# Kernel optimization log

Hardware: AMD Instinct MI355X
Metric: run time of the kernel (lower is better)

Reference implementation:

```python
import jax, jax.numpy as jnp
from jax import lax

D_MODEL = 2048
BATCH = 1
SEQ = 16384
DEPTH = 1
DEC_BATCH = 32
DEC_SEQ = 4
PAST_LEN = 16384

POOL_WIDTH = D_MODEL // 2
POOL_WINDOWS = (2, 4, 8, 16)
POOL_GROUP = POOL_WIDTH // len(POOL_WINDOWS)
POOL_STATE = max(POOL_WINDOWS) - 1
HEAD_DIM = 128
N_HEADS = (D_MODEL - POOL_WIDTH) // HEAD_DIM
ATTN_WIDTH = N_HEADS * HEAD_DIM
DILATIONS = ((128, 1), (512, 4), (2048, 16))
MAX_WINDOW = 2048
Q_BLOCK = 128
ROPE_THETA = 10000.0
N_MEM = 256
MEM_HEADS = 4
MEM_HEAD_DIM = 128
MEM_WIDTH = MEM_HEADS * MEM_HEAD_DIM
D_FF = 5632
CONV_WIDTH = 3
EPS = 1e-6
NEG_INF = -1e30
IN_WIDTH = POOL_WIDTH + 3 * ATTN_WIDTH


def _rms_norm(x, gain):
    xf = x.astype(jnp.float32)
    y = xf * lax.rsqrt(jnp.mean(xf * xf, axis=-1, keepdims=True) + EPS)
    return (y * gain.astype(jnp.float32)).astype(x.dtype)


def _rope(x, pos):
    half = HEAD_DIM // 2
    inv = 1.0 / (ROPE_THETA ** (jnp.arange(half, dtype=jnp.float32) * (2.0 / HEAD_DIM)))
    ang = pos.astype(jnp.float32)[:, None] * inv[None, :]
    cos = jnp.cos(ang)[None, :, None, :]
    sin = jnp.sin(ang)[None, :, None, :]
    xf = x.astype(jnp.float32)
    x1, x2 = xf[..., :half], xf[..., half:]
    return jnp.concatenate([x1 * cos - x2 * sin, x1 * sin + x2 * cos], axis=-1).astype(x.dtype)


def _multi_scale_pool(u_ext, pos, w_pool, pool_scale):
    t = pos.shape[0]
    prefix = u_ext.shape[1] - t
    uf = u_ext.astype(jnp.float32)
    cs = jnp.concatenate([jnp.zeros_like(uf[:, :1]), jnp.cumsum(uf, axis=1)], axis=1)
    end = cs[:, prefix + 1:]
    u_t = uf[:, prefix:]
    outs = []
    for g, w in enumerate(POOL_WINDOWS):
        sl = slice(g * POOL_GROUP, (g + 1) * POOL_GROUP)
        start = cs[:, prefix + 1 - w: prefix + 1 - w + t, sl]
        cnt = jnp.minimum(pos + 1, w).astype(jnp.float32)[None, :, None]
        diff = (end[..., sl] - start) / cnt - u_t[..., sl]
        outs.append(jnp.einsum("btc,cd->btd", diff, w_pool[g].astype(jnp.float32)))
    y = jnp.concatenate(outs, axis=-1) * pool_scale.astype(jnp.float32)
    return y.astype(u_ext.dtype)


def _dilated_block(q, qpos, qidx, k_ext, v_ext):
    scale = HEAD_DIM ** -0.5
    outs, lses = [], []
    for window, dil in DILATIONS:
        dist = dil * jnp.arange(window // dil + 1)
        valid = (qpos[:, None] - dist[None, :]) >= 0
        idx = jnp.maximum(qidx[:, None] - dist[None, :], 0)
        kg = jnp.take(k_ext, idx, axis=1)
        vg = jnp.take(v_ext, idx, axis=1)
        s = jnp.einsum("bthd,btkhd->bthk", q, kg, preferred_element_type=jnp.float32) * scale
        s = jnp.where(valid[None, :, None, :], s, NEG_INF)
        m = jnp.max(s, axis=-1, keepdims=True)
        e = jnp.exp(s - m)
        den = jnp.sum(e, axis=-1)
        o = jnp.einsum("bthk,btkhd->bthd", e, vg.astype(jnp.float32)) / den[..., None]
        outs.append(o)
        lses.append(m[..., 0] + jnp.log(den))
    w = jax.nn.softmax(jnp.stack(lses, axis=0), axis=0)
    out = jnp.sum(w[..., None] * jnp.stack(outs, axis=0), axis=0)
    return out.astype(q.dtype)


def _dilated_attention(q, pos, k_ext, v_ext):
    t = q.shape[1]
    prefix = k_ext.shape[1] - t
    qidx = prefix + jnp.arange(t)
    if t % Q_BLOCK == 0 and t > Q_BLOCK:
        def blk(b):
            s0 = b * Q_BLOCK
            return _dilated_block(lax.dynamic_slice_in_dim(q, s0, Q_BLOCK, 1),
                                  lax.dynamic_slice_in_dim(pos, s0, Q_BLOCK, 0),
                                  lax.dynamic_slice_in_dim(qidx, s0, Q_BLOCK, 0),
                                  k_ext, v_ext)
        o = lax.map(blk, jnp.arange(t // Q_BLOCK))
        return jnp.moveaxis(o, 0, 1).reshape(q.shape)
    return _dilated_block(q, pos, qidx, k_ext, v_ext)


def _memory_kv(mem, norm_src, w_k, w_v, k_norm):
    b, n = mem.shape[:2]
    m = _rms_norm(mem, norm_src)
    k = _rms_norm((m @ w_k).reshape(b, n, MEM_HEADS, MEM_HEAD_DIM), k_norm)
    v = (m @ w_v).reshape(b, n, MEM_HEADS, MEM_HEAD_DIM)
    return k, v


def _memory_attention(h, mem_k, mem_v, w_q, q_norm, w_o):
    b, t = h.shape[:2]
    q = _rms_norm((h @ w_q).reshape(b, t, MEM_HEADS, MEM_HEAD_DIM), q_norm)
    s = jnp.einsum("bthd,bmhd->bhtm", q, mem_k, preferred_element_type=jnp.float32) * (MEM_HEAD_DIM ** -0.5)
    p = jax.nn.softmax(s, axis=-1)
    o = jnp.einsum("bhtm,bmhd->bthd", p, mem_v.astype(jnp.float32))
    return o.reshape(b, t, MEM_WIDTH).astype(h.dtype) @ w_o


def _conv_ffn(h, conv_prev, w_gate, w_up, conv_w, conv_b, w_down):
    t = h.shape[1]
    g = h @ w_gate
    up = h @ w_up
    g_ext = jnp.concatenate([conv_prev, g], axis=1)
    c = conv_b + sum(g_ext[:, j:j + t] * conv_w[j] for j in range(CONV_WIDTH))
    y = (jax.nn.silu(c) * up) @ w_down
    return y, g_ext[:, -(CONV_WIDTH - 1):]


def _layer(x, pos, pool_prev, k_prev, v_prev, mem_k, mem_v, conv_prev, p):
    b, t = x.shape[:2]
    h = _rms_norm(x, p["norm_mix"])
    proj = h @ p["w_in"]
    u = proj[..., :POOL_WIDTH]
    q = proj[..., POOL_WIDTH:POOL_WIDTH + ATTN_WIDTH].reshape(b, t, N_HEADS, HEAD_DIM)
    k = proj[..., POOL_WIDTH + ATTN_WIDTH:POOL_WIDTH + 2 * ATTN_WIDTH].reshape(b, t, N_HEADS, HEAD_DIM)
    v = proj[..., POOL_WIDTH + 2 * ATTN_WIDTH:].reshape(b, t, N_HEADS, HEAD_DIM)
    q = _rope(_rms_norm(q, p["q_norm"]), pos)
    k = _rope(_rms_norm(k, p["k_norm"]), pos)
    u_ext = jnp.concatenate([pool_prev, u], axis=1)
    pool_out = _multi_scale_pool(u_ext, pos, p["w_pool"], p["pool_scale"])
    attn_out = _dilated_attention(q, pos, jnp.concatenate([k_prev, k], axis=1),
                                  jnp.concatenate([v_prev, v], axis=1))
    mixed = jnp.concatenate([pool_out, attn_out.reshape(b, t, ATTN_WIDTH)], axis=-1)
    x = x + mixed @ p["w_out"]
    x = x + _memory_attention(_rms_norm(x, p["norm_mem"]), mem_k, mem_v,
                              p["w_mem_q"], p["mem_q_norm"], p["w_mem_o"])
    f, conv_state = _conv_ffn(_rms_norm(x, p["norm_ffn"]), conv_prev, p["w_gate"], p["w_up"],
                              p["conv_w"], p["conv_b"], p["w_down"])
    x = x + f
    return x, u_ext[:, -POOL_STATE:], k, v, conv_state


def setup_inputs(seed: int = 0) -> dict:
    key = jax.random.key(seed)
    ks = iter(jax.random.split(key, 40))
    f32 = jnp.float32

    def nrm(shape, scale):
        return jax.random.normal(next(ks), shape, f32) * scale

    def gain(shape):
        return 1.0 + nrm(shape, 0.02)

    win_buf = min(MAX_WINDOW, PAST_LEN)
    return {
        "x_prompt": nrm((BATCH, SEQ, D_MODEL), 1.0),
        "x_sample": nrm((DEC_BATCH, DEC_SEQ, D_MODEL), 1.0),
        "state_pool": nrm((DEPTH, DEC_BATCH, POOL_STATE, POOL_WIDTH), 1.0),
        "cache_win_k": nrm((DEPTH, DEC_BATCH, win_buf, N_HEADS, HEAD_DIM), 1.0),
        "cache_win_v": nrm((DEPTH, DEC_BATCH, win_buf, N_HEADS, HEAD_DIM), 1.0),
        "cache_mem_k": nrm((DEPTH, DEC_BATCH, N_MEM, MEM_HEADS, MEM_HEAD_DIM), 1.0),
        "cache_mem_v": nrm((DEPTH, DEC_BATCH, N_MEM, MEM_HEADS, MEM_HEAD_DIM), 1.0),
        "state_conv": nrm((DEPTH, DEC_BATCH, CONV_WIDTH - 1, D_FF), 1.0),
        "mem_prompt": nrm((BATCH, N_MEM, D_MODEL), 1.0),
        "norm_mix": gain((DEPTH, D_MODEL)),
        "w_in": nrm((DEPTH, D_MODEL, IN_WIDTH), D_MODEL ** -0.5),
        "q_norm": gain((DEPTH, HEAD_DIM)),
        "k_norm": gain((DEPTH, HEAD_DIM)),
        "w_pool": nrm((DEPTH, len(POOL_WINDOWS), POOL_GROUP, POOL_GROUP), POOL_GROUP ** -0.5),
        "pool_scale": gain((DEPTH, POOL_WIDTH)),
        "w_out": nrm((DEPTH, D_MODEL, D_MODEL), D_MODEL ** -0.5),
        "norm_mem": gain((DEPTH, D_MODEL)),
        "norm_mem_src": gain((DEPTH, D_MODEL)),
        "w_mem_q": nrm((DEPTH, D_MODEL, MEM_WIDTH), D_MODEL ** -0.5),
        "w_mem_k": nrm((DEPTH, D_MODEL, MEM_WIDTH), D_MODEL ** -0.5),
        "w_mem_v": nrm((DEPTH, D_MODEL, MEM_WIDTH), D_MODEL ** -0.5),
        "mem_q_norm": gain((DEPTH, MEM_HEAD_DIM)),
        "mem_k_norm": gain((DEPTH, MEM_HEAD_DIM)),
        "w_mem_o": nrm((DEPTH, MEM_WIDTH, D_MODEL), MEM_WIDTH ** -0.5),
        "norm_ffn": gain((DEPTH, D_MODEL)),
        "w_gate": nrm((DEPTH, D_MODEL, D_FF), D_MODEL ** -0.5),
        "w_up": nrm((DEPTH, D_MODEL, D_FF), D_MODEL ** -0.5),
        "conv_w": nrm((DEPTH, CONV_WIDTH, D_FF), CONV_WIDTH ** -0.5),
        "conv_b": nrm((DEPTH, D_FF), 0.02),
        "w_down": nrm((DEPTH, D_FF, D_MODEL), D_FF ** -0.5),
    }


def reference(x_prompt, x_sample, state_pool, cache_win_k, cache_win_v, cache_mem_k, cache_mem_v,
              state_conv, mem_prompt, norm_mix, w_in, q_norm, k_norm, w_pool, pool_scale, w_out,
              norm_mem, norm_mem_src, w_mem_q, w_mem_k, w_mem_v, mem_q_norm, mem_k_norm, w_mem_o,
              norm_ffn, w_gate, w_up, conv_w, conv_b, w_down):
    bp, tp = x_prompt.shape[:2]
    ts = x_sample.shape[1]
    pos_p = jnp.arange(tp)
    pos_s = PAST_LEN + jnp.arange(ts)
    keep_p = min(MAX_WINDOW, tp)
    dt = x_prompt.dtype
    xp, xs = x_prompt, x_sample
    p_pool, p_k, p_v, p_mk, p_mv, p_conv = [], [], [], [], [], []
    s_pool, s_k, s_v, s_conv = [], [], [], []
    for l in range(DEPTH):
        prm = {
            "norm_mix": norm_mix[l], "w_in": w_in[l], "q_norm": q_norm[l], "k_norm": k_norm[l],
            "w_pool": w_pool[l], "pool_scale": pool_scale[l], "w_out": w_out[l],
            "norm_mem": norm_mem[l], "w_mem_q": w_mem_q[l], "mem_q_norm": mem_q_norm[l],
            "w_mem_o": w_mem_o[l], "norm_ffn": norm_ffn[l], "w_gate": w_gate[l], "w_up": w_up[l],
            "conv_w": conv_w[l], "conv_b": conv_b[l], "w_down": w_down[l],
        }
        mk, mv = _memory_kv(mem_prompt, norm_mem_src[l], w_mem_k[l], w_mem_v[l], mem_k_norm[l])
        xp, pool_st, kp, vp, conv_st = _layer(
            xp, pos_p,
            jnp.zeros((bp, POOL_STATE, POOL_WIDTH), dt),
            jnp.zeros((bp, MAX_WINDOW, N_HEADS, HEAD_DIM), dt),
            jnp.zeros((bp, MAX_WINDOW, N_HEADS, HEAD_DIM), dt),
            mk, mv,
            jnp.zeros((bp, CONV_WIDTH - 1, D_FF), dt), prm)
        p_pool.append(pool_st); p_k.append(kp[:, -keep_p:]); p_v.append(vp[:, -keep_p:])
        p_mk.append(mk); p_mv.append(mv); p_conv.append(conv_st)
        xs, pool_st_s, ks_new, vs_new, conv_st_s = _layer(
            xs, pos_s, state_pool[l], cache_win_k[l], cache_win_v[l],
            cache_mem_k[l], cache_mem_v[l], state_conv[l], prm)
        s_pool.append(pool_st_s); s_k.append(ks_new); s_v.append(vs_new); s_conv.append(conv_st_s)
    return (xp, xs,
            jnp.stack(p_pool), jnp.stack(p_k), jnp.stack(p_v), jnp.stack(p_mk), jnp.stack(p_mv), jnp.stack(p_conv),
            jnp.stack(s_pool), jnp.stack(s_k), jnp.stack(s_v), jnp.stack(s_conv))
```

## Files before the change

kernel.hip:

```cpp
#include <hip/hip_runtime.h>
#include <hip/hip_cooperative_groups.h>
#include <cstdio>
#include <cstdint>
namespace cg = cooperative_groups;

#ifndef MK_COOP
#define MK_COOP 1
#endif
#ifndef PHMASK
#define PHMASK 0x3fff
#endif

#define LAS __attribute__((address_space(3)))
typedef unsigned short bf16_t;
typedef short bf16x8 __attribute__((ext_vector_type(8)));
typedef float f32x4 __attribute__((ext_vector_type(4)));
typedef float f32x16 __attribute__((ext_vector_type(16)));
typedef unsigned u32x4 __attribute__((ext_vector_type(4)));
typedef unsigned u32x2 __attribute__((ext_vector_type(2)));
typedef short s16x4 __attribute__((ext_vector_type(4)));
typedef float f32x2_t __attribute__((ext_vector_type(2)));
typedef __bf16 bf16x2_t __attribute__((ext_vector_type(2)));

constexpr int T = 16384, D = 2048, NS = 128, MR = T + NS, MP = 16640;
// ... 565 lines not shown
        for (int r = 0; r < 16; ++r) sacc[r] = 0.f;
#pragma unroll
        for (int s = 0; s < 8; ++s) sacc = __builtin_amdgcn_mfma_f32_32x32x16_bf16(kc[s], *(const LAS bf16x8*)(ql + s * 32), sacc, 0, 0, 0);
        if (PIPE && kb + 1 < nkb) {
            kp_ += kstep_;
#pragma unroll
            for (int s = 0; s < 8; ++s) kc[s] = *(const bf16x8*)(kp_ + 16 * s);
        }
        if (MASK && (kb == 0 || kb == nkb - 1 || p0 + d * kb * 32 < 0)) {
#pragma unroll
            for (int r = 0; r < 16; ++r) { const int kk = kb * 32 + crow(r, hf); const int j = 128 + qi - kk; const bool ok = (j >= 0) && (j <= 128) && (p0 + d * kk >= 0); sacc[r] = ok ? sacc[r] : -INFINITY; }
        }
        float mx = sacc[0];
#pragma unroll
        for (int r = 1; r < 16; ++r) mx = fmaxf(mx, sacc[r]);
        mx = fmaxf(mx, __shfl_xor(mx, 32));
        const float mn = fmaxf(m, mx * scale_log2), alpha = __builtin_amdgcn_exp2f(m - mn); m = mn;
        float ls = 0.f;
#pragma unroll
        for (int r = 0; r < 16; ++r) { const float p = __builtin_amdgcn_exp2f(__builtin_fmaf(sacc[r], scale_log2, -mn)); ls += p; sacc[r] = p; }
        l = l * alpha + ls;
        if (__builtin_amdgcn_ballot_w64(alpha != 1.f) != 0ull) {
#pragma unroll
            for (int mb = 0; mb < 4; ++mb)
#pragma unroll
                for (int r = 0; r < 16; ++r) o[mb][r] *= alpha;
        }
        bf16x8 pf[2];
#pragma unroll
        for (int st = 0; st < 2; ++st) { u32x4 w; w.x = pk2(sacc[8 * st + 0], sacc[8 * st + 1]); w.y = pk2(sacc[8 * st + 2], sacc[8 * st + 3]); w.z = pk2(sacc[8 * st + 4], sacc[8 * st + 5]); w.w = pk2(sacc[8 * st + 6], sacc[8 * st + 7]);
            pf[st] = __builtin_bit_cast(bf16x8, w); }
#pragma unroll
        for (int j = 0; j < 8; ++j) { const int id = lane + 64 * j; *(LAS bf16x8*)(vl + (id >> 4) * VP + (id & 15) * 16) = vc[j]; }
        if (PIPE && kb + 1 < nkb) {
            vp_ += vstep_;
#pragma unroll
            for (int j = 0; j < 8; ++j) vc[j] = *(const bf16x8*)(vp_ + j * vj_);
        }
        LDS_WAIT();
        {
            const LAS unsigned char* trb = vl + (4 * hf + ((lane & 15) >> 2)) * VP + ((lane >> 4) & 1) * 32 + 8 * (lane & 3);
#pragma unroll
            for (int mb = 0; mb < 4; ++mb)
#pragma unroll
                for (int st = 0; st < 2; ++st) {
                    const s16x4 lo = __builtin_amdgcn_ds_read_tr16_b64_v4i16((LAS s16x4*)(trb + (16 * st) * VP + 64 * mb));
                    const s16x4 hi = __builtin_amdgcn_ds_read_tr16_b64_v4i16((LAS s16x4*)(trb + (16 * st + 8) * VP + 64 * mb));
                    const bf16x8 a = __builtin_shufflevector(lo, hi, 0, 1, 2, 3, 4, 5, 6, 7);
                    o[mb] = __builtin_amdgcn_mfma_f32_32x32x16_bf16(a, pf[st], o[mb], 0, 0, 0); } }
        LDS_WAIT();
    }
    l += __shfl_xor(l, 32);
    const float inv = 1.f / l;
    if (qi < nq) {
        bf16_t* orow = obase + (size_t)qi * opitch;
#pragma unroll
        for (int mb = 0; mb < 4; ++mb)
#pragma unroll
            for (int g4 = 0; g4 < 4; ++g4) { u32x2 w; w.x = pk2(o[mb][4 * g4] * inv, o[mb][4 * g4 + 1] * inv); w.y = pk2(o[mb][4 * g4 + 2] * inv, o[mb][4 * g4 + 3] * inv);
                *(u32x2*)(orow + 32 * mb + 8 * g4 + 4 * hf) = w; }
        if (lsebase && hf == 0) lsebase[(size_t)qi * lsepitch] = m * 0.6931471805599453f + logf(l);
    }
}

template <int W>
__device__ __forceinline__ void pool_strip(const bf16_t* proj, bf16_t* diff, int r0, int c0) {
    u32x4 raw[W + 7];
#pragma unroll
    for (int i = 0; i < W + 7; ++i) { const int t = r0 - (W - 1) + i; raw[i] = (u32x4){0u, 0u, 0u, 0u}; if (t >= 0) raw[i] = *(const u32x4*)(proj + (size_t)t * INW + c0); }
    float s[8];
#pragma unroll
    for (int e = 0; e < 8; ++e) s[e] = 0.f;
#pragma unroll
    for (int i = 0; i < W - 1; ++i) { float f[8]; unpack8(raw[i], f);
#pragma unroll
        for (int e = 0; e < 8; ++e) s[e] += f[e]; }
#pragma unroll
    for (int i = 0; i < 8; ++i) { float f[8], fo[8], dv[8]; unpack8(raw[W - 1 + i], f); unpack8(raw[i], fo);
        const int row = r0 + i; const float inv = 1.f / (float)(row + 1 < W ? row + 1 : W);
#pragma unroll
        for (int e = 0; e < 8; ++e) { s[e] += f[e]; dv[e] = s[e] * inv - f[e]; s[e] -= fo[e]; }
        *(u32x4*)(diff + (size_t)row * 1024 + c0) = pack8(dv); }
}
__device__ __forceinline__ void mem_att_unit_lds(const LAS unsigned char* kl, const LAS unsigned char* vl2, const bf16_t* qbase, const float* qgain, const float* qssq, float scale_log2, bf16_t* obase, int lane) {
    const int qi = lane & 31, hf = lane >> 5;
    const bf16_t* qrow = qbase + (size_t)qi * MEMW;
    bf16x8 qf[8];
#pragma unroll
    for (int s = 0; s < 8; ++s) qf[s] = *(const bf16x8*)(qrow + 16 * s + 8 * hf);
    {   const f32x4 q0 = *(const f32x4*)(qssq + qi * 8), q1 = *(const f32x4*)(qssq + qi * 8 + 4);
        const float r1 = rsqrtf(((q0.x + q0.y) + (q0.z + q0.w) + (q1.x + q1.y) + (q1.z + q1.w)) * (1.f / D) + EPS);
        float ss = 0.f;
#pragma unroll
        for (int s = 0; s < 8; ++s) { float f[8]; unpack8(__builtin_bit_cast(u32x4, qf[s]), f);
#pragma unroll
            for (int e = 0; e < 8; ++e) { const float t = f[e] * r1; ss += t * t; } }
        ss += __shfl_xor(ss, 32);
        const float r = rsqrtf(ss * (1.f / HD) + EPS) * r1;
#pragma unroll
        for (int s = 0; s < 8; ++s) { float f[8]; unpack8(__builtin_bit_cast(u32x4, qf[s]), f);
#pragma unroll
            for (int e = 0; e < 8; ++e) f[e] = f[e] * r * qgain[16 * s + 8 * hf + e];
            qf[s] = __builtin_bit_cast(bf16x8, pack8(f)); } }
    f32x16 o[4];
#pragma unroll
    for (int mb = 0; mb < 4; ++mb)
#pragma unroll
        for (int r = 0; r < 16; ++r) o[mb][r] = 0.f;
    float m = -1e30f, l = 0.f;
    const LAS unsigned char* kp = kl + qi * VP + hf * 16;
    const LAS unsigned char* trb = vl2 + (4 * hf + ((lane & 15) >> 2)) * VP + ((lane >> 4) & 1) * 32 + 8 * (lane & 3);
#pragma unroll 2
    for (int kb = 0; kb < 8; ++kb) {
        f32x16 sacc;
#pragma unroll
        for (int r = 0; r < 16; ++r) sacc[r] = 0.f;
#pragma unroll
        for (int s = 0; s < 8; ++s) sacc = __builtin_amdgcn_mfma_f32_32x32x16_bf16(*(const LAS bf16x8*)(kp + kb * 32 * VP + s * 32), qf[s], sacc, 0, 0, 0);
        float mx = sacc[0];
#pragma unroll
        for (int r = 1; r < 16; ++r) mx = fmaxf(mx, sacc[r]);
        mx = fmaxf(mx, __shfl_xor(mx, 32));
        const float mn = fmaxf(m, mx * scale_log2), alpha = __builtin_amdgcn_exp2f(m - mn); m = mn;
        float ls = 0.f;
#pragma unroll
        for (int r = 0; r < 16; ++r) { const float p = __builtin_amdgcn_exp2f(__builtin_fmaf(sacc[r], scale_log2, -mn)); ls += p; sacc[r] = p; }
        l = l * alpha + ls;
        if (__builtin_amdgcn_ballot_w64(alpha != 1.f) != 0ull) {
#pragma unroll
            for (int mb = 0; mb < 4; ++mb)
#pragma unroll
                for (int r = 0; r < 16; ++r) o[mb][r] *= alpha;
        }
        bf16x8 pf[2];
#pragma unroll
        for (int st = 0; st < 2; ++st) { u32x4 w; w.x = pk2(sacc[8 * st + 0], sacc[8 * st + 1]); w.y = pk2(sacc[8 * st + 2], sacc[8 * st + 3]); w.z = pk2(sacc[8 * st + 4], sacc[8 * st + 5]); w.w = pk2(sacc[8 * st + 6], sacc[8 * st + 7]);
            pf[st] = __builtin_bit_cast(bf16x8, w); }
#pragma unroll
        for (int mb = 0; mb < 4; ++mb)
#pragma unroll
            for (int st = 0; st < 2; ++st) {
                const s16x4 lo = __builtin_amdgcn_ds_read_tr16_b64_v4i16((LAS s16x4*)(trb + (kb * 32 + 16 * st) * VP + 64 * mb));
                const s16x4 hi = __builtin_amdgcn_ds_read_tr16_b64_v4i16((LAS s16x4*)(trb + (kb * 32 + 16 * st + 8) * VP + 64 * mb));
                const bf16x8 a = __builtin_shufflevector(lo, hi, 0, 1, 2, 3, 4, 5, 6, 7);
                o[mb] = __builtin_amdgcn_mfma_f32_32x32x16_bf16(a, pf[st], o[mb], 0, 0, 0); }
    }
    l += __shfl_xor(l, 32);
    const float inv = 1.f / l;
    bf16_t* orow = obase + (size_t)qi * MEMW;
#pragma unroll
    for (int mb = 0; mb < 4; ++mb)
#pragma unroll
        for (int g4 = 0; g4 < 4; ++g4) { u32x2 w; w.x = pk2(o[mb][4 * g4] * inv, o[mb][4 * g4 + 1] * inv); w.y = pk2(o[mb][4 * g4 + 2] * inv, o[mb][4 * g4 + 3] * inv);
            *(u32x2*)(orow + 32 * mb + 8 * g4 + 4 * hf) = w; }
}

typedef __attribute__((address_space(4))) const Args CArgs;
__device__ __forceinline__ CArgs* phase_args() { CArgs* p = (CArgs*)__builtin_amdgcn_kernarg_segment_ptr(); asm volatile("" : "+s"(p)); return p; }
constexpr int NPH = 14;
__global__ void __launch_bounds__(512, 2) mega_fwd(Args args) {
    extern __shared__ __attribute__((aligned(16))) unsigned char lds_raw[];
    LAS unsigned char* lds = (LAS unsigned char*)lds_raw;
    const int tid = threadIdx.x, lane = tid & 63, wave = __builtin_amdgcn_readfirstlane(tid >> 6);
    const int G = gridDim.x, bx = blockIdx.x;
    const int gw = bx * 8 + wave, NGW = G * 8;
    const int gt = bx * 512 + tid, NGT = G * 512;
#define out (pa->out)
#define WSP (pa->ws)
#define x_prompt (pa->in[0])
#define x_sample (pa->in[1])
#define state_pool (pa->in[2])
#define cache_win_k (pa->in[3])
#define cache_win_v (pa->in[4])
#define cache_mem_k (pa->in[5])
#define cache_mem_v (pa->in[6])
#define state_conv (pa->in[7])
#define mem_prompt (pa->in[8])
#define norm_mix (pa->in[9])
#define w_in (pa->in[10])
#define q_norm (pa->in[11])
#define k_norm (pa->in[12])
#define w_pool (pa->in[13])
#define pool_scale (pa->in[14])
#define w_out (pa->in[15])
#define norm_mem (pa->in[16])
#define norm_mem_src (pa->in[17])
#define w_mem_q (pa->in[18])
#define w_mem_k (pa->in[19])
#define w_mem_v (pa->in[20])
#define mem_q_norm (pa->in[21])
#define mem_k_norm (pa->in[22])
#define w_mem_o (pa->in[23])
#define norm_ffn (pa->in[24])
#define w_gate (pa->in[25])
#define w_up (pa->in[26])
#define conv_w (pa->in[27])
#define conv_b (pa->in[28])
#define w_down (pa->in[29])
#define WT_IN ((bf16_t*)(WSP + WS_WIN))
#define WT_OUT ((bf16_t*)(WSP + WS_WOUT))
#define WT_MQ ((bf16_t*)(WSP + WS_WMQ))
#define WT_MKV ((bf16_t*)(WSP + WS_WMKV))
#define WT_MO ((bf16_t*)(WSP + WS_WMO))
#define WT_GU ((bf16_t*)(WSP + WS_WGU))
#define WT_DN ((bf16_t*)(WSP + WS_WDN))
#define WT_POOL ((bf16_t*)(WSP + WS_WPOOL))
#define MK ((bf16_t*)(WSP + WS_MK))
#define MV ((bf16_t*)(WSP + WS_MV))
#define MN ((bf16_t*)(WSP + WS_MN))
#define MEMKV ((float*)(WSP + WS_MEMKV))
#define CMK ((bf16_t*)(WSP + WS_CMK))
#define CMV ((bf16_t*)(WSP + WS_CMV))
#define LSE ((float*)(WSP + WS_LSE))
#define H ((bf16_t*)(WSP + WS_H))
#define XRES ((float*)(WSP + WS_XRES))
#define QM ((bf16_t*)(WSP + WS_QM))
#define OM ((bf16_t*)(WSP + WS_OM))
#define PROJ ((bf16_t*)(WSP + WS_PROJ))
#define QN ((bf16_t*)(WSP + WS_QN))
#define KN ((bf16_t*)(WSP + WS_KN))
#define DIFF ((bf16_t*)(WSP + WS_DIFF))
#define MIXED ((bf16_t*)(WSP + WS_MIXED))
#define OP ((bf16_t*)(WSP + WS_OP))
#define PSSQ1 ((float*)(WSP))
#define PSSQ2 ((float*)(WSP + 512 * 1024))
#define SSQ1 ((float*)(WSP + WS_SSQ1))
#define SSQ2 ((float*)(WSP + WS_SSQ2))
#define FIRSTG ((float*)(WSP + WS_FG))
#define FIRSTUP ((float*)(WSP + WS_FU))
#define LASTG ((float*)(WSP + WS_LG))
#define GB ((bf16_t*)(WSP + WS_G))
#define UPB ((bf16_t*)(WSP + WS_UP))
    volatile LAS unsigned* bst = (volatile LAS unsigned*)(lds + LDS_BYTES - 16);
    if (tid == 0) { bst[0] = 0u; bst[1] = 0u; }
    __syncthreads();
    XcdBarrier gbar = xcd_barrier_post((unsigned*)(args.ws + WS_BAR), bst);
    const int lo = args.ph_lo, hi = args.ph_hi;
// ... 81 lines not shown
                    const float* gp = hh < 8 ? q_norm : k_norm; const f32x4 g1 = *(const f32x4*)(gp + sub * 4), g2 = *(const f32x4*)(gp + 64 + sub * 4);
                    float o1[4], o2[4];
#pragma unroll
                    for (int e = 0; e < 4; ++e) { const float y1 = x1[e] * rstd * g1[e], y2 = x2[e] * rstd * g2[e]; o1[e] = y1 * cs[e] - y2 * sn[e]; o2[e] = y1 * sn[e] + y2 * cs[e]; }
                    bf16_t* dst = (hh < 8 ? QN : KN) + (size_t)row * 1024 + (hh & 7) * 128 + sub * 4;
                    u32x2 w1, w2; w1.x = pk2(o1[0], o1[1]); w1.y = pk2(o1[2], o1[3]); w2.x = pk2(o2[0], o2[1]); w2.y = pk2(o2[2], o2[3]);
                    *(u32x2*)dst = w1; *(u32x2*)(dst + 64) = w2;
                    if (hh >= 8 && row >= T - 2048) { float* ko = (row < T ? out + O_PWK + (size_t)(row - (T - 2048)) * 1024 : out + O_SWK + (size_t)(row - T) * 1024) + (hh - 8) * 128 + sub * 4;
                        *(f32x4*)ko = (f32x4){o1[0], o1[1], o1[2], o1[3]}; *(f32x4*)(ko + 64) = (f32x4){o2[0], o2[1], o2[2], o2[3]}; } }
                if (row >= T - 2048) { float* vo = row < T ? out + O_PWV + (size_t)(row - (T - 2048)) * 1024 : out + O_SWV + (size_t)(row - T) * 1024;
#pragma unroll
                    for (int j = 0; j < 2; ++j) { float f[8]; unpack8(*(const u32x4*)(pr + 3072 + lane * 8 + 512 * j), f);
                        *(f32x4*)(vo + lane * 8 + 512 * j) = (f32x4){f[0], f[1], f[2], f[3]}; *(f32x4*)(vo + lane * 8 + 512 * j + 4) = (f32x4){f[4], f[5], f[6], f[7]}; } }
#pragma unroll
                for (int i = 0; i < 8; ++i) ra[i] = rn[i];
            }
#undef P2_LOAD
        }
        for (int it = gw; it < 4 * (T / 16); it += NGW) {
            const int g = it & 3, sp = it >> 2, r0 = (2 * sp + (lane >> 5)) * 8, c0 = g * 256 + (lane & 31) * 8;
            if (g == 0) pool_strip<2>(PROJ, DIFF, r0, c0); else if (g == 1) pool_strip<4>(PROJ, DIFF, r0, c0); else if (g == 2) pool_strip<8>(PROJ, DIFF, r0, c0); else pool_strip<16>(PROJ, DIFF, r0, c0);
        }
        for (int it = gw; it < 4 * (NS / 2); it += NGW) {
            const int g = it & 3, rp = it >> 2, row = T + 2 * rp + (lane >> 5), c0 = g * 256 + (lane & 31) * 8, w = 2 << g;
            float acc[8], cur[8];
#pragma unroll
            for (int e = 0; e < 8; ++e) { acc[e] = 0.f; cur[e] = 0.f; }
            const int b = (row - T) >> 2, tq = (row - T) & 3;
            for (int j = 0; j < w; ++j) { const int e15 = 15 + tq - j; float f[8];
                if (e15 >= 15) unpack8(*(const u32x4*)(PROJ + (size_t)(T + b * 4 + e15 - 15) * INW + c0), f);
                else { const float* sp = state_pool + ((size_t)b * 15 + e15) * 1024 + c0; const f32x4 a = *(const f32x4*)sp, bb = *(const f32x4*)(sp + 4);
                    f[0] = a.x; f[1] = a.y; f[2] = a.z; f[3] = a.w; f[4] = bb.x; f[5] = bb.y; f[6] = bb.z; f[7] = bb.w; }
#pragma unroll
                for (int e = 0; e < 8; ++e) { acc[e] += f[e]; if (j == 0) cur[e] = f[e]; } }
            float dv[8];
#pragma unroll
            for (int e = 0; e < 8; ++e) dv[e] = acc[e] / (float)w - cur[e];
            *(u32x4*)(DIFF + (size_t)row * 1024 + c0) = pack8(dv);
        }
        for (int idx = gt; idx < 15 * 1024 + 32 * 15 * 1024; idx += NGT) {
            if (idx < 15 * 1024) { const int e = idx >> 10, c = idx & 1023; out[O_PSP + idx] = bf2f(PROJ[(size_t)(T - 15 + e) * INW + c]); }
            else { const int j = idx - 15 * 1024, b = j / (15 * 1024), e = (j >> 10) % 15, c = j & 1023;
                out[O_SSP + j] = (e + 4 < 15) ? state_pool[((size_t)b * 15 + e + 4) * 1024 + c] : bf2f(PROJ[(size_t)(T + b * 4 + e + 4 - 15) * INW + c]); }
        }
        for (int row = gw; row < NMEM; row += NGW) {
            const float* kp = MEMKV + (size_t)row * 1024 + lane * 8; const f32x4 a = *(const f32x4*)kp, b = *(const f32x4*)(kp + 4);
            float f[8] = {a.x, a.y, a.z, a.w, b.x, b.y, b.z, b.w}; float ss = 0.f;
#pragma unroll
            for (int e = 0; e < 8; ++e) ss += f[e] * f[e];
            ss += __shfl_xor(ss, 1); ss += __shfl_xor(ss, 2); ss += __shfl_xor(ss, 4); ss += __shfl_xor(ss, 8);
            const float rstd = rsqrtf(ss * (1.f / HD) + EPS);
#pragma unroll
            for (int e = 0; e < 8; ++e) f[e] = f[e] * rstd * mem_k_norm[(lane & 15) * 8 + e];
            float* ko = out + O_PMK + (size_t)row * 512 + lane * 8; *(f32x4*)ko = (f32x4){f[0], f[1], f[2], f[3]}; *(f32x4*)(ko + 4) = (f32x4){f[4], f[5], f[6], f[7]};
            *(u32x4*)(MK + (size_t)row * 512 + lane * 8) = pack8(f);
            const float* vp = kp + 512; const f32x4 c = *(const f32x4*)vp, dd = *(const f32x4*)(vp + 4);
            float* vo = out + O_PMV + (size_t)row * 512 + lane * 8; *(f32x4*)vo = c; *(f32x4*)(vo + 4) = dd;
            float fv[8] = {c.x, c.y, c.z, c.w, dd.x, dd.y, dd.z, dd.w}; *(u32x4*)(MV + (size_t)row * 512 + lane * 8) = pack8(fv);
        }
    }
    SEAM(2);
    if (IN(3)) { CArgs* pa = phase_args();
        { pg8::Gemm g{DIFF, WT_POOL, 1024, 256, 256, 512}; pg8::StaticOrder S; S.init(MP, 1024, G, bx); pg8::EpiBf16 E{MIXED, D}; pg8::gemm_phase(lds, g, S, E); }
        __syncthreads();
        {   LAS unsigned char* vl = lds + wave * (32 * VP);
            constexpr int NU_S = 32 * 72;
            for (int u = gw; u < NU_S; u += NGW) {
                const int b = u / 72, rem = u % 72, h = rem / 9, kind = rem % 9;
                const int g = kind == 0 ? 0 : (kind < 5 ? 1 : 2), d = kind == 0 ? 1 : (kind < 5 ? 4 : 16), tq0 = kind == 0 ? 0 : (kind < 5 ? kind - 1 : kind - 5), nq = kind == 0 ? 4 : 1;
                KVSample kv{cache_win_k + ((size_t)b * 2048) * 1024 + h * 128, cache_win_v + ((size_t)b * 2048) * 1024 + h * 128,
                            out + O_SWK + ((size_t)b * 4) * 1024 + h * 128, out + O_SWV + ((size_t)b * 4) * 1024 + h * 128};
                const size_t qr = (size_t)(T + b * 4 + tq0);
                att_unit<KVSample, true, false>(kv, 5, 2048 + tq0 - 128 * d, d, 2048 + tq0 + nq - 1, QN + qr * 1024 + h * 128, 1024, nq, nullptr, nullptr, 0, SCALE_LOG2,
                                                OP + ((size_t)g * MP + qr) * 1024 + h * 128, 1024, LSE + ((size_t)g * MP + qr) * 8 + h, 8, vl, lane);
            }
            __syncthreads(); }
        {   LAS unsigned char* kl = lds; LAS unsigned char* vl2 = lds + 256 * VP;
            constexpr int NGRP = 3 * 8 * 128;
            bf16x8 pk[8], pv[8];
#define DG_DECODE(gid_) const int g_ = (gid_) >> 10, h_ = ((gid_) >> 7) & 7, w_ = (gid_) & 127, d_ = g_ == 0 ? 1 : (g_ == 1 ? 4 : 16), ng_ = 128 / d_, r_ = w_ / ng_, i0_ = (w_ % ng_) * 128
#define DG_LOAD(gid_) do { DG_DECODE(gid_); _Pragma("unroll") for (int j = 0; j < 8; ++j) { const int key = (tid >> 4) + 32 * j, chk = tid & 15; const int pos = r_ + d_ * (i0_ - 128 + key); \
        pk[j] = (bf16x8){0, 0, 0, 0, 0, 0, 0, 0}; pv[j] = pk[j]; if (pos >= 0) { pk[j] = *(const bf16x8*)(KN + (size_t)pos * 1024 + h_ * 128 + chk * 8); pv[j] = *(const bf16x8*)(PROJ + (size_t)pos * INW + 3072 + h_ * 128 + chk * 8); } } } while (0)
            const bool bal = (G == 256);
            const int vj = (bx & 7) * 28 + ((bx >> 3) - 4);
            int gid = bal ? (bx < 32 ? bx * 4 : 128 + vj) : bx;
            const int gstep = bal ? (bx < 32 ? 1 : 224) : G, gend = bal && bx < 32 ? bx * 4 + 4 : NGRP;
            bf16x8 qf[8];
#define DG_QLOAD(gid_) do { const int g2 = (gid_) >> 10, h2 = ((gid_) >> 7) & 7, w2 = (gid_) & 127, d2 = g2 == 0 ? 1 : (g2 == 1 ? 4 : 16), n2 = 128 / d2, r2 = w2 / n2, i2 = (w2 % n2) * 128; \
        const int tq2 = r2 + d2 * (i2 + 32 * (wave & 3) + (lane & 31)); _Pragma("unroll") for (int s2 = 0; s2 < 8; ++s2) qf[s2] = *(const bf16x8*)(QN + (size_t)tq2 * 1024 + h2 * 128 + 16 * s2 + 8 * (lane >> 5)); } while (0)
            if (gid < gend) { DG_LOAD(gid); DG_QLOAD(gid); }
            for (; gid < gend; gid += gstep) {
#pragma unroll
                for (int j = 0; j < 8; ++j) { const int key = (tid >> 4) + 32 * j, chk = tid & 15; *(LAS bf16x8*)(kl + key * VP + chk * 16) = pk[j]; *(LAS bf16x8*)(vl2 + key * VP + chk * 16) = pv[j]; }
                __syncthreads();
                if (gid + gstep < gend) DG_LOAD(gid + gstep);
                DG_DECODE(gid);
                const int ju = wave & 3, half = wave >> 2, qi = lane & 31, hf = lane >> 5;
                const int tq = r_ + d_ * (i0_ + 32 * ju + qi);
                const int pu0 = r_ + d_ * (i0_ + 32 * ju - 128);
                f32x16 o[4];
#pragma unroll
                for (int mb = 0; mb < 4; ++mb)
#pragma unroll
                    for (int r = 0; r < 16; ++r) o[mb][r] = 0.f;
                float m = -1e30f, l = 0.f;
                const LAS unsigned char* kp = kl + (32 * ju + qi) * VP + hf * 16;
                const LAS unsigned char* trb = vl2 + (32 * ju + 4 * hf + ((lane & 15) >> 2)) * VP + ((lane >> 4) & 1) * 32 + 8 * (lane & 3);
                const int kb0 = half ? 3 : 0, kb1 = half ? 5 : 3;
                for (int kb = kb0; kb < kb1; ++kb) {
                    f32x16 sacc;
#pragma unroll
                    for (int r = 0; r < 16; ++r) sacc[r] = 0.f;
#pragma unroll
                    for (int s2 = 0; s2 < 8; ++s2) sacc = __builtin_amdgcn_mfma_f32_32x32x16_bf16(*(const LAS bf16x8*)(kp + kb * 32 * VP + s2 * 32), qf[s2], sacc, 0, 0, 0);
                    if (kb == 0 || kb == 4 || pu0 + d_ * kb * 32 < 0) {
#pragma unroll
                        for (int r = 0; r < 16; ++r) { const int kk = kb * 32 + crow(r, hf); const int jj = 128 + qi - kk; const bool ok = (jj >= 0) && (jj <= 128) && (pu0 + d_ * kk >= 0); sacc[r] = ok ? sacc[r] : -INFINITY; }
                    }
                    float mx = sacc[0];
#pragma unroll
                    for (int r = 1; r < 16; ++r) mx = fmaxf(mx, sacc[r]);
                    mx = fmaxf(mx, __shfl_xor(mx, 32));
                    const float mn = fmaxf(m, mx * SCALE_LOG2), alpha = __builtin_amdgcn_exp2f(m - mn); m = mn;
                    float ls = 0.f;
#pragma unroll
                    for (int r = 0; r < 16; ++r) { const float p = __builtin_amdgcn_exp2f(__builtin_fmaf(sacc[r], SCALE_LOG2, -mn)); ls += p; sacc[r] = p; }
                    l = l * alpha + ls;
                    if (__builtin_amdgcn_ballot_w64(alpha != 1.f) != 0ull) {
#pragma unroll
                        for (int mb = 0; mb < 4; ++mb)
#pragma unroll
                            for (int r = 0; r < 16; ++r) o[mb][r] *= alpha;
                    }
                    bf16x8 pf[2];
#pragma unroll
                    for (int st = 0; st < 2; ++st) { u32x4 w; w.x = pk2(sacc[8 * st + 0], sacc[8 * st + 1]); w.y = pk2(sacc[8 * st + 2], sacc[8 * st + 3]); w.z = pk2(sacc[8 * st + 4], sacc[8 * st + 5]); w.w = pk2(sacc[8 * st + 6], sacc[8 * st + 7]);
                        pf[st] = __builtin_bit_cast(bf16x8, w); }
#pragma unroll
                    for (int mb = 0; mb < 4; ++mb)
#pragma unroll
                        for (int st = 0; st < 2; ++st) {
                            const s16x4 lo = __builtin_amdgcn_ds_read_tr16_b64_v4i16((LAS s16x4*)(trb + (kb * 32 + 16 * st) * VP + 64 * mb));
                            const s16x4 hi = __builtin_amdgcn_ds_read_tr16_b64_v4i16((LAS s16x4*)(trb + (kb * 32 + 16 * st + 8) * VP + 64 * mb));
                            const bf16x8 a = __builtin_shufflevector(lo, hi, 0, 1, 2, 3, 4, 5, 6, 7);
                            o[mb] = __builtin_amdgcn_mfma_f32_32x32x16_bf16(a, pf[st], o[mb], 0, 0, 0); }
                }
                l += __shfl_xor(l, 32);
                if (gid + gstep < gend) DG_QLOAD(gid + gstep);
                __syncthreads();
                LAS float* part = (LAS float*)(kl + ju * 17408);
                if (half) {
#pragma unroll
                    for (int mb = 0; mb < 4; ++mb)
#pragma unroll
                        for (int r = 0; r < 16; ++r) part[(mb * 16 + r) * 64 + lane] = o[mb][r];
                    part[64 * 64 + lane] = m; part[65 * 64 + lane] = l;
                }
                __syncthreads();
                if (!half) {
                    const float mB = part[64 * 64 + lane], lB = part[65 * 64 + lane];
                    const float mt = fmaxf(m, mB), aA = __builtin_amdgcn_exp2f(m - mt), aB = __builtin_amdgcn_exp2f(mB - mt);
                    const float lt = l * aA + lB * aB, inv = 1.f / lt;
                    bf16_t* orow = OP + ((size_t)g_ * MP + tq) * 1024 + h_ * 128;
#pragma unroll
                    for (int mb = 0; mb < 4; ++mb)
#pragma unroll
                        for (int g4 = 0; g4 < 4; ++g4) { float v4[4];
#pragma unroll
                            for (int e = 0; e < 4; ++e) v4[e] = (o[mb][4 * g4 + e] * aA + part[(mb * 16 + 4 * g4 + e) * 64 + lane] * aB) * inv;
                            u32x2 w; w.x = pk2(v4[0], v4[1]); w.y = pk2(v4[2], v4[3]); *(u32x2*)(orow + 32 * mb + 8 * g4 + 4 * hf) = w; }
                    if (hf == 0) LSE[((size_t)g_ * MP + tq) * 8 + h_] = mt * 0.6931471805599453f + logf(lt);
                }
                __syncthreads();
            }
#undef DG_LOAD
#undef DG_QLOAD
#undef DG_DECODE
        }
    }
    SEAM(3);
    if (IN(4)) { CArgs* pa = phase_args();
        for (int idx0 = gt; idx0 < MR * 128; idx0 += 2 * NGT) {
            u32x4 ra[2][3]; float lw[2][3];
#pragma unroll
            for (int q = 0; q < 2; ++q) { const int idx = idx0 + q * NGT; if (idx < MR * 128) { const int row = idx >> 7, ch = idx & 127, h = ch >> 4;
#pragma unroll
                for (int g = 0; g < 3; ++g) { lw[q][g] = LSE[((size_t)g * MP + row) * 8 + h]; ra[q][g] = *(const u32x4*)(OP + ((size_t)g * MP + row) * 1024 + ch * 8); } } }
#pragma unroll
            for (int q = 0; q < 2; ++q) { const int idx = idx0 + q * NGT; if (idx < MR * 128) { const int row = idx >> 7, ch = idx & 127;
                const float mx = fmaxf(lw[q][0], fmaxf(lw[q][1], lw[q][2])); float w0 = __expf(lw[q][0] - mx), w1 = __expf(lw[q][1] - mx), w2 = __expf(lw[q][2] - mx); const float iz = 1.f / (w0 + w1 + w2); w0 *= iz; w1 *= iz; w2 *= iz;
                float a[8], b[8], c[8], o[8]; unpack8(ra[q][0], a); unpack8(ra[q][1], b); unpack8(ra[q][2], c);
#pragma unroll
                for (int e = 0; e < 8; ++e) o[e] = w0 * a[e] + w1 * b[e] + w2 * c[e];
                *(u32x4*)(MIXED + (size_t)row * D + 1024 + ch * 8) = pack8(o); } }
        }
    }
    SEAM(4);
    if (IN(5)) { CArgs* pa = phase_args();
        skinny_gemm<4>(lds, MIXED + (size_t)T * D, D, WT_OUT, D, D, D / 16, 1, bx, G, wave, lane, tid, SkResN{x_sample, XRES + (size_t)T * D, H + (size_t)T * D, SSQ1 + T});
        pg8::Gemm g{MIXED, WT_OUT, D, D, D, 0}; pg8::StaticOrder S; S.init(T, D, G, bx); pg8::EpiResN E{x_prompt, XRES, H, PSSQ1, (LAS float*)(lds + 131072)}; pg8::gemm_phase(lds, g, S, E); }
    SEAM(5);
    if (IN(7)) { CArgs* pa = phase_args();
        {
            constexpr int I_G = 32 * 88, I_DN = 88 * 32;
            const int nidle = G > 128 ? G - 128 : G, myi = G > 128 ? bx - 128 : bx;
            if (myi >= 0) { LAS float* scr = (LAS float*)(lds + wave * 17408);
                for (int it = myi * 8 + wave; it < 2 * I_G + I_DN; it += nidle * 8) { int r = it;
                    if (r < I_G) { transpose_mat(w_gate, D, FF, WT_GU, 1, 0, nullptr, norm_ffn, r, scr, lane); continue; } r -= I_G;
                    if (r < I_G) { transpose_mat(w_up, D, FF, WT_GU, 2, 0, nullptr, norm_ffn, r, scr, lane); continue; } r -= I_G;
                    transpose_mat(w_down, FF, D, WT_DN, 0, 0, nullptr, nullptr, r, scr, lane); }
                for (int idx = myi * 512 + tid; idx < 2 * 524288; idx += nidle * 512) {
                    const int which = idx >= 524288, i8 = which ? idx - 524288 : idx; const float* src = (which ? cache_mem_v : cache_mem_k) + (size_t)i8 * 8;
                    const f32x4 a = *(const f32x4*)src, b = *(const f32x4*)(src + 4); float f[8] = {a.x, a.y, a.z, a.w, b.x, b.y, b.z, b.w};
                    *(u32x4*)((which ? CMV : CMK) + (size_t)i8 * 8) = pack8(f); }
                __syncthreads(); } }
        skinny_gemm<2>(lds, H + (size_t)T * D, D, WT_MQ, D, D, MEMW / 16, 1, bx, G, wave, lane, tid, SkBf16{QM + (size_t)T * MEMW, MEMW});
        pg8::Gemm g{H, WT_MQ, D, D, D, 0}; pg8::StaticOrder S; S.init(T, MEMW, G, bx); pg8::EpiBf16 E{QM, MEMW}; pg8::gemm_phase(lds, g, S, E); }
    SEAM(7);
    if (IN(8)) { CArgs* pa = phase_args();
        LAS unsigned char* kl = lds; LAS unsigned char* vl2 = lds + 256 * VP;
        for (int grp0 = bx; grp0 < 256; grp0 += G) { const int grp = (G == 256) ? (grp0 & 7) * 32 + (grp0 >> 3) : grp0; const int h = grp >> 6;
#pragma unroll
            for (int j = 0; j < 8; ++j) { const int id = tid + 512 * j, key = id >> 4, chk = id & 15;
                *(LAS bf16x8*)(kl + key * VP + chk * 16) = *(const bf16x8*)(MK + (size_t)key * MEMW + h * 128 + chk * 8);
                *(LAS bf16x8*)(vl2 + key * VP + chk * 16) = *(const bf16x8*)(MV + (size_t)key * MEMW + h * 128 + chk * 8); }
            __syncthreads();
            const int ib = (grp * 8 + wave) & 511;
            mem_att_unit_lds(kl, vl2, QM + (size_t)(ib * 32) * MEMW + h * 128, mem_q_norm, PSSQ1 + (size_t)ib * 32 * 8, SCALE_LOG2, OM + (size_t)(ib * 32) * MEMW + h * 128, lane);
            __syncthreads();
        }
        {   LAS unsigned char* vl = lds + wave * (32 * VP);
            for (int s2 = gw; s2 < 128 * 16; s2 += NGW) if ((s2 & 15) == 0) { const int s1 = s2 >> 4, b = s1 >> 2, h = s1 & 3; KVBf16 kv{CMK + (size_t)b * 256 * 512 + h * 128, CMV + (size_t)b * 256 * 512 + h * 128, 512, 512};
                att_unit<KVBf16, false, true>(kv, 8, 0, 1, 255, QM + (size_t)(T + b * 4) * 512 + h * 128, 512, 4, mem_q_norm, SSQ1 + T + b * 4, 1, SCALE_LOG2, OM + (size_t)(T + b * 4) * 512 + h * 128, 512, nullptr, 0, vl, lane); }
            __syncthreads(); }
    }
    SEAM(8);
    if (IN(9)) { CArgs* pa = phase_args();
        skinny_gemm<4>(lds, OM + (size_t)T * MEMW, MEMW, WT_MO, MEMW, MEMW, D / 16, 1, bx, G, wave, lane, tid, SkResN{XRES + (size_t)T * D, XRES + (size_t)T * D, H + (size_t)T * D, SSQ2 + T});
        pg8::Gemm g{OM, WT_MO, MEMW, MEMW, MEMW, 0}; pg8::StaticOrder S; S.init(T, D, G, bx); pg8::EpiResN E{XRES, XRES, H, PSSQ2, (LAS float*)(lds + 131072)}; pg8::gemm_phase(lds, g, S, E); }
    SEAM(9);
    if (IN(11)) { CArgs* pa = phase_args();
        skinny_gemm_nt<3>(lds, H + (size_t)T * D, D, WT_GU, D, D, 2 * FF / 16, 1, bx, G, wave, lane, tid, SkGU{GB + (size_t)T * FF, UPB + (size_t)T * FF, SSQ2 + T});
        pg8::Gemm g{H, WT_GU, D, D, D, 0}; pg8::StaticOrder S; S.init(T, 2 * FF, G, bx); pg8::EpiGUConv E{UPB, PSSQ2, conv_w, conv_b, FIRSTG, FIRSTUP, LASTG, (LAS float*)(lds + 131072 + 4096)}; pg8::gemm_phase(lds, g, S, E); }
    SEAM(11);
    if (IN(12)) { CArgs* pa = phase_args();
        constexpr int NCH = FF / 8;
        for (int idx = gt; idx < 64 * 2 * NCH; idx += NGT) {
            const int ch = idx % NCH, c0 = ch * 8, j = (idx / NCH) & 1, pm = idx / (2 * NCH), row = pm * 256 + j;
            float a[8];
#pragma unroll
            for (int e = 0; e < 8; ++e) { const int f = c0 + e; const float gc = FIRSTG[((size_t)pm * 2 + j) * FF + f], uu = FIRSTUP[((size_t)pm * 2 + j) * FF + f];
                float g1, g2;
                if (j == 0) { g1 = pm ? LASTG[((size_t)(pm - 1) * 2 + 1) * FF + f] : 0.f; g2 = pm ? LASTG[((size_t)(pm - 1) * 2 + 0) * FF + f] : 0.f; }
                else { g1 = FIRSTG[((size_t)pm * 2 + 0) * FF + f]; g2 = pm ? LASTG[((size_t)(pm - 1) * 2 + 1) * FF + f] : 0.f; }
                const float c = conv_b[f] + conv_w[f] * g2 + conv_w[FF + f] * g1 + conv_w[2 * FF + f] * gc; a[e] = c / (1.f + __expf(-c)) * uu; }
            *(u32x4*)(UPB + (size_t)row * FF + c0) = pack8(a);
        }
        for (int idx = gt; idx < 32 * NCH; idx += NGT) {
            const int b = idx / NCH, ch = idx % NCH, c0 = ch * 8;
            float cw0[8], cw1[8], cw2[8], cbv[8], g2[8], g1[8];
            const float* sp = state_conv + ((size_t)b * 2) * FF + c0;
#pragma unroll
            for (int e = 0; e < 8; ++e) { cw0[e] = conv_w[c0 + e]; cw1[e] = conv_w[FF + c0 + e]; cw2[e] = conv_w[2 * FF + c0 + e]; cbv[e] = conv_b[c0 + e]; g2[e] = sp[e]; g1[e] = sp[FF + e]; }
            for (int i = 0; i < 4; ++i) { const int row = T + b * 4 + i; float gc[8], uu[8], a[8];
                unpack8(*(const u32x4*)(GB + (size_t)row * FF + c0), gc); unpack8(*(const u32x4*)(UPB + (size_t)row * FF + c0), uu);
#pragma unroll
                for (int e = 0; e < 8; ++e) { const float c = cbv[e] + cw0[e] * g2[e] + cw1[e] * g1[e] + cw2[e] * gc[e]; a[e] = c / (1.f + __expf(-c)) * uu[e]; g2[e] = g1[e]; g1[e] = gc[e]; }
                *(u32x4*)(UPB + (size_t)row * FF + c0) = pack8(a); }
        }
        for (int idx = gt; idx < 2 * FF + 32 * 2 * FF; idx += NGT) {
            if (idx < 2 * FF) { const int j = idx / FF, f = idx % FF; out[O_PSC + idx] = LASTG[((size_t)63 * 2 + j) * FF + f]; }
            else { const int q = idx - 2 * FF, b = q / (2 * FF), j = (q / FF) & 1, f = q % FF; out[O_SSC + q] = bf2f(GB[(size_t)(T + b * 4 + 2 + j) * FF + f]); }
        }
    }
    SEAM(12);
    if (IN(13)) { CArgs* pa = phase_args();
        skinny_gemm<4>(lds, UPB + (size_t)T * FF, FF, WT_DN, FF, FF, D / 16, 1, bx, G, wave, lane, tid, SkRes{XRES + (size_t)T * D, out + (size_t)T * D});
        pg8::Gemm g{UPB, WT_DN, FF, FF, FF, 0}; pg8::StaticOrder S; S.init(T, D, G, bx); pg8::EpiRes E{XRES, XRES, MP, out, T}; pg8::gemm_phase(lds, g, S, E); }
#undef IN
#undef SEAM
}

#undef out
#undef H
#undef WSP
extern "C" void kernel_launch(void* const* d_in, const int* in_sizes, int n_in, void* d_out, int out_size, void* d_ws, size_t ws_size, hipStream_t stream) {
    static int grid = 0;
    if (grid == 0) {
        if (n_in != 30 || (size_t)out_size != O_END || ws_size < WS_END4) { fprintf(stderr, "kernel_launch: unexpected shapes: n_in %d out %d ws %zu (need %zu)\n", n_in, out_size, ws_size, (size_t)WS_END); grid = -1; return; }
        int dev = 0, cus = 0, per_cu = 0;
        if (hipGetDevice(&dev) != hipSuccess || hipDeviceGetAttribute(&cus, hipDeviceAttributeMultiprocessorCount, dev) != hipSuccess) { grid = -1; return; }
        if (hipFuncSetAttribute((const void*)mega_fwd, hipFuncAttributeMaxDynamicSharedMemorySize, LDS_BYTES) != hipSuccess) { fprintf(stderr, "kernel_launch: hipFuncSetAttribute failed\n"); grid = -1; return; }
        if (hipOccupancyMaxActiveBlocksPerMultiprocessor(&per_cu, (const void*)mega_fwd, 512, LDS_BYTES) != hipSuccess || per_cu < 1) { fprintf(stderr, "kernel_launch: occupancy query gives %d\n", per_cu); per_cu = 1; }
        (void)hipGetLastError();
        grid = cus * 1;
    }
    if (grid < 0) return;
    if (hipMemsetAsync((char*)d_ws + WS_BAR, 0, WS_BAR_BYTES, stream) != hipSuccess) { fprintf(stderr, "kernel_launch: memset of the barrier words failed\n"); return; }
    Args a{};
    for (int i = 0; i < 30; ++i) a.in[i] = (const float*)d_in[i];
    a.out = (float*)d_out; a.ws = (unsigned char*)d_ws;
#if MK_COOP
    a.ph_lo = 0; a.ph_hi = NPH; a.coop = 1;
    void* kargs[] = {&a};
    hipError_t e = hipLaunchCooperativeKernel((const void*)mega_fwd, dim3(grid), dim3(512), kargs, LDS_BYTES, stream);
    if (e != hipSuccess) fprintf(stderr, "kernel_launch: cooperative launch failed: %s (grid %d)\n", hipGetErrorString(e), grid);
#else
    for (int ph = 0; ph < NPH; ++ph) {
        a.ph_lo = ph; a.ph_hi = ph + 1; a.coop = 0;
        hipLaunchKernelGGL(mega_fwd, dim3(grid), dim3(512), LDS_BYTES, stream, a);
    }
#endif
}
```

Measured before the change: 2.040 ms.

## Route decode memory attention through LDS-staged MFMA unit and simplify block ordering

Decode-group memory cross-attention now stages each batch/head's 256 cached keys and values into LDS per block and runs them through the MFMA-based mem_att_unit_lds, instead of the per-wave att_unit path that used only one of every 16 waves. The unit gains parameters for query count and partial sum-of-squares count, so it can handle 4-query decode groups with clamped loads and masked stores. The swizzled block-to-group mappings in the dilated-window and prompt memory attention phases are replaced with plain linear ones. Only one wave per block does the decode MFMA work, so the other waves sit idle after the load, and the 4-query tile wastes most of the 32-row MFMA.

```diff
diff --git a/kernel.hip b/kernel.hip
--- a/kernel.hip
+++ b/kernel.hip
@@ -671,14 +671,14 @@
         for (int e = 0; e < 8; ++e) { s[e] += f[e]; dv[e] = s[e] * inv - f[e]; s[e] -= fo[e]; }
         *(u32x4*)(diff + (size_t)row * 1024 + c0) = pack8(dv); }
 }
-__device__ __forceinline__ void mem_att_unit_lds(const LAS unsigned char* kl, const LAS unsigned char* vl2, const bf16_t* qbase, const float* qgain, const float* qssq, float scale_log2, bf16_t* obase, int lane) {
-    const int qi = lane & 31, hf = lane >> 5;
-    const bf16_t* qrow = qbase + (size_t)qi * MEMW;
+__device__ __forceinline__ void mem_att_unit_lds(const LAS unsigned char* kl, const LAS unsigned char* vl2, const bf16_t* qbase, const float* qgain, const float* qssq, int qnp, int nq, float scale_log2, bf16_t* obase, int lane) {
+    const int qi = lane & 31, hf = lane >> 5, qic = qi < nq ? qi : nq - 1;
+    const bf16_t* qrow = qbase + (size_t)qic * MEMW;
     bf16x8 qf[8];
 #pragma unroll
     for (int s = 0; s < 8; ++s) qf[s] = *(const bf16x8*)(qrow + 16 * s + 8 * hf);
-    {   const f32x4 q0 = *(const f32x4*)(qssq + qi * 8), q1 = *(const f32x4*)(qssq + qi * 8 + 4);
-        const float r1 = rsqrtf(((q0.x + q0.y) + (q0.z + q0.w) + (q1.x + q1.y) + (q1.z + q1.w)) * (1.f / D) + EPS);
+    {   float q1s = 0.f; for (int i = 0; i < qnp; ++i) q1s += qssq[qic * qnp + i];
+        const float r1 = rsqrtf(q1s * (1.f / D) + EPS);
         float ss = 0.f;
 #pragma unroll
         for (int s = 0; s < 8; ++s) { float f[8]; unpack8(__builtin_bit_cast(u32x4, qf[s]), f);
@@ -736,12 +736,12 @@
     }
     l += __shfl_xor(l, 32);
     const float inv = 1.f / l;
-    bf16_t* orow = obase + (size_t)qi * MEMW;
+    if (qi < nq) { bf16_t* orow = obase + (size_t)qi * MEMW;
 #pragma unroll
     for (int mb = 0; mb < 4; ++mb)
 #pragma unroll
         for (int g4 = 0; g4 < 4; ++g4) { u32x2 w; w.x = pk2(o[mb][4 * g4] * inv, o[mb][4 * g4 + 1] * inv); w.y = pk2(o[mb][4 * g4 + 2] * inv, o[mb][4 * g4 + 3] * inv);
-            *(u32x2*)(orow + 32 * mb + 8 * g4 + 4 * hf) = w; }
+            *(u32x2*)(orow + 32 * mb + 8 * g4 + 4 * hf) = w; } }
 }
 
 typedef __attribute__((address_space(4))) const Args CArgs;
@@ -989,8 +989,7 @@
 #define DG_LOAD(gid_) do { DG_DECODE(gid_); _Pragma("unroll") for (int j = 0; j < 8; ++j) { const int key = (tid >> 4) + 32 * j, chk = tid & 15; const int pos = r_ + d_ * (i0_ - 128 + key); \
         pk[j] = (bf16x8){0, 0, 0, 0, 0, 0, 0, 0}; pv[j] = pk[j]; if (pos >= 0) { pk[j] = *(const bf16x8*)(KN + (size_t)pos * 1024 + h_ * 128 + chk * 8); pv[j] = *(const bf16x8*)(PROJ + (size_t)pos * INW + 3072 + h_ * 128 + chk * 8); } } } while (0)
             const bool bal = (G == 256);
-            const int vj = (bx & 7) * 28 + ((bx >> 3) - 4);
-            int gid = bal ? (bx < 32 ? bx * 4 : 128 + vj) : bx;
+            int gid = bal ? (bx < 32 ? bx * 4 : 128 + (bx - 32)) : bx;
             const int gstep = bal ? (bx < 32 ? 1 : 224) : G, gend = bal && bx < 32 ? bx * 4 + 4 : NGRP;
             bf16x8 qf[8];
 #define DG_QLOAD(gid_) do { const int g2 = (gid_) >> 10, h2 = ((gid_) >> 7) & 7, w2 = (gid_) & 127, d2 = g2 == 0 ? 1 : (g2 == 1 ? 4 : 16), n2 = 128 / d2, r2 = w2 / n2, i2 = (w2 % n2) * 128; \
@@ -1126,20 +1125,26 @@
     SEAM(7);
     if (IN(8)) { CArgs* pa = phase_args();
         LAS unsigned char* kl = lds; LAS unsigned char* vl2 = lds + 256 * VP;
-        for (int grp0 = bx; grp0 < 256; grp0 += G) { const int grp = (G == 256) ? (grp0 & 7) * 32 + (grp0 >> 3) : grp0; const int h = grp >> 6;
+        for (int grp = bx; grp < 256; grp += G) { const int h = grp >> 6;
 #pragma unroll
             for (int j = 0; j < 8; ++j) { const int id = tid + 512 * j, key = id >> 4, chk = id & 15;
                 *(LAS bf16x8*)(kl + key * VP + chk * 16) = *(const bf16x8*)(MK + (size_t)key * MEMW + h * 128 + chk * 8);
                 *(LAS bf16x8*)(vl2 + key * VP + chk * 16) = *(const bf16x8*)(MV + (size_t)key * MEMW + h * 128 + chk * 8); }
             __syncthreads();
             const int ib = (grp * 8 + wave) & 511;
-            mem_att_unit_lds(kl, vl2, QM + (size_t)(ib * 32) * MEMW + h * 128, mem_q_norm, PSSQ1 + (size_t)ib * 32 * 8, SCALE_LOG2, OM + (size_t)(ib * 32) * MEMW + h * 128, lane);
+            mem_att_unit_lds(kl, vl2, QM + (size_t)(ib * 32) * MEMW + h * 128, mem_q_norm, PSSQ1 + (size_t)ib * 32 * 8, 8, 32, SCALE_LOG2, OM + (size_t)(ib * 32) * MEMW + h * 128, lane);
             __syncthreads();
         }
-        {   LAS unsigned char* vl = lds + wave * (32 * VP);
-            for (int s2 = gw; s2 < 128 * 16; s2 += NGW) if ((s2 & 15) == 0) { const int s1 = s2 >> 4, b = s1 >> 2, h = s1 & 3; KVBf16 kv{CMK + (size_t)b * 256 * 512 + h * 128, CMV + (size_t)b * 256 * 512 + h * 128, 512, 512};
-                att_unit<KVBf16, false, true>(kv, 8, 0, 1, 255, QM + (size_t)(T + b * 4) * 512 + h * 128, 512, 4, mem_q_norm, SSQ1 + T + b * 4, 1, SCALE_LOG2, OM + (size_t)(T + b * 4) * 512 + h * 128, 512, nullptr, 0, vl, lane); }
-            __syncthreads(); }
+        for (int s1 = bx; s1 < 128; s1 += G) { const int b = s1 >> 2, h = s1 & 3;
+            const bf16_t* ck = CMK + (size_t)b * 256 * 512 + h * 128; const bf16_t* cv = CMV + (size_t)b * 256 * 512 + h * 128;
+#pragma unroll
+            for (int j = 0; j < 8; ++j) { const int id = tid + 512 * j, key = id >> 4, chk = id & 15;
+                *(LAS bf16x8*)(kl + key * VP + chk * 16) = *(const bf16x8*)(ck + (size_t)key * MEMW + chk * 8);
+                *(LAS bf16x8*)(vl2 + key * VP + chk * 16) = *(const bf16x8*)(cv + (size_t)key * MEMW + chk * 8); }
+            __syncthreads();
+            if (wave == 0) mem_att_unit_lds(kl, vl2, QM + (size_t)(T + b * 4) * MEMW + h * 128, mem_q_norm, SSQ1 + T + b * 4, 1, 4, SCALE_LOG2, OM + (size_t)(T + b * 4) * MEMW + h * 128, lane);
+            __syncthreads();
+        }
     }
     SEAM(8);
     if (IN(9)) { CArgs* pa = phase_args();
```

New measurement: 2.039 ms. About the same (-0.1%).
